# Kernel tuning notes

Hardware: AMD Instinct MI355X
Metric: run time of the kernel (lower is better)

The kernel has to match this reference:

```python
"""Hybrid bidirectional encoder layer (DEPTH layers) applied to two request groups with shared weights.

Per layer (sandwich RMSNorm + adaLN shift/scale/gate from the conditioning vector c around every sub-layer):
  1. half-step SwiGLU FFN (residual weight 1/2)
  2. parallel token mixing on one normalised input: ONE combined input projection whose columns are split into
     [MLA q-latent | MLA kv-latent | MLA shared rotary key | RG-LRU x-branch | RG-LRU gelu-gate branch |
      attention merge gate | LRU merge gate]; branch A = multi-head latent attention (bidirectional),
     branch B = centred short conv + bidirectional RG-LRU; each branch projected to D_MODEL, merged by
     per-channel sigmoid gates, then ONE output projection
  3. half-step SwiGLU FFN (residual weight 1/2)
Inputs : x_prompt (BATCH, SEQ, D_MODEL), x_sample (DEC_BATCH, DEC_SEQ, D_MODEL),
         c_prompt (BATCH, D_MODEL), c_sample (DEC_BATCH, D_MODEL), weights stacked over DEPTH.
Outputs: (y_prompt (BATCH, SEQ, D_MODEL), y_sample (DEC_BATCH, DEC_SEQ, D_MODEL)).
"""
import jax, jax.numpy as jnp
from jax import lax

D_MODEL = 1024
BATCH = 16
SEQ = 2048
DEPTH = 1
DEC_BATCH = 16
DEC_SEQ = 4096

N_HEADS = 8
QK_NOPE_DIM = 64
QK_ROPE_DIM = 32
QK_DIM = QK_NOPE_DIM + QK_ROPE_DIM
V_HEAD_DIM = 64
Q_LORA_RANK = 256
KV_LORA_RANK = 128
ATTN_WIDTH = N_HEADS * V_HEAD_DIM
ROPE_THETA = 10000.0
Q_BLOCK = 128
LRU_WIDTH = D_MODEL
LRU_BLOCKS = 8
LRU_BLOCK_DIM = LRU_WIDTH // LRU_BLOCKS
CONV_WIDTH = 4
LRU_C = 8.0
N_DIRECTIONS = 2
D_FF = 2816
FFN_RESIDUAL = 0.5
N_SUBLAYERS = 3
EPS = 1e-6
SPLIT_POINTS = (
    Q_LORA_RANK,
    Q_LORA_RANK + KV_LORA_RANK,
    Q_LORA_RANK + KV_LORA_RANK + QK_ROPE_DIM,
    Q_LORA_RANK + KV_LORA_RANK + QK_ROPE_DIM + LRU_WIDTH,
    Q_LORA_RANK + KV_LORA_RANK + QK_ROPE_DIM + 2 * LRU_WIDTH,
    Q_LORA_RANK + KV_LORA_RANK + QK_ROPE_DIM + 2 * LRU_WIDTH + D_MODEL,
)
COMBINED_WIDTH = Q_LORA_RANK + KV_LORA_RANK + QK_ROPE_DIM + 2 * LRU_WIDTH + 2 * D_MODEL


def rmsnorm(x, g):
    xf = x.astype(jnp.float32)
    y = xf * lax.rsqrt(jnp.mean(xf * xf, axis=-1, keepdims=True) + EPS)
    return (y * g.astype(jnp.float32)).astype(x.dtype)


def rope_tables(seq_len):
    inv = 1.0 / (ROPE_THETA ** (jnp.arange(0, QK_ROPE_DIM, 2, dtype=jnp.float32) / QK_ROPE_DIM))
    ang = jnp.arange(seq_len, dtype=jnp.float32)[:, None] * inv[None, :]
    return jnp.cos(ang), jnp.sin(ang)


def apply_rope(x, cos, sin):
    x1, x2 = jnp.split(x.astype(jnp.float32), 2, axis=-1)
    c = cos[None, :, None, :]
    s = sin[None, :, None, :]
    return jnp.concatenate([x1 * c - x2 * s, x2 * c + x1 * s], axis=-1).astype(x.dtype)


def swiglu(h, w_gu, w_down):
    g, u = jnp.split(h @ w_gu, 2, axis=-1)
    return (jax.nn.silu(g) * u) @ w_down


def bidir_attention(q, k, v):
    b, s = q.shape[0], q.shape[1]
    nb = s // Q_BLOCK
    qb = q.reshape(b, nb, Q_BLOCK, N_HEADS, QK_DIM).transpose(1, 0, 2, 3, 4)
    scale = QK_DIM ** -0.5

    def one_block(qblk):
        sc = jnp.einsum("bqhd,bkhd->bhqk", qblk, k, preferred_element_type=jnp.float32) * scale
        p = jax.nn.softmax(sc, axis=-1)
        return jnp.einsum("bhqk,bkhd->bqhd", p.astype(v.dtype), v)

    o = lax.map(one_block, qb)
    return o.transpose(1, 0, 2, 3, 4).reshape(b, s, ATTN_WIDTH)


def mla_branch(c_q, c_kv, k_rope, cos, sin, g_q_norm, g_kv_norm, w_q_b, w_kv_b, w_attn_o):
    b, s = c_q.shape[0], c_q.shape[1]
    q = (rmsnorm(c_q, g_q_norm) @ w_q_b).reshape(b, s, N_HEADS, QK_DIM)
    q = jnp.concatenate([q[..., :QK_NOPE_DIM], apply_rope(q[..., QK_NOPE_DIM:], cos, sin)], axis=-1)
    kv = (rmsnorm(c_kv, g_kv_norm) @ w_kv_b).reshape(b, s, N_HEADS, QK_NOPE_DIM + V_HEAD_DIM)
    k_nope, v = kv[..., :QK_NOPE_DIM], kv[..., QK_NOPE_DIM:]
    k_r = apply_rope(k_rope[:, :, None, :], cos, sin)
    k = jnp.concatenate([k_nope, jnp.broadcast_to(k_r, (b, s, N_HEADS, QK_ROPE_DIM))], axis=-1)
    return bidir_attention(q, k, v) @ w_attn_o


def centred_depthwise_conv(x, w, bias):
    s = x.shape[1]
    left = (CONV_WIDTH - 1) // 2
    right = CONV_WIDTH - 1 - left
    xp = jnp.pad(x, ((0, 0), (left, right), (0, 0)))
    out = bias + xp[:, 0:s, :] * w[0]
    for j in range(1, CONV_WIDTH):
        out = out + xp[:, j:j + s, :] * w[j]
    return out


def block_diag_linear(x, w, bias):
    b, s = x.shape[0], x.shape[1]
    xb = x.reshape(b, s, LRU_BLOCKS, LRU_BLOCK_DIM)
    return jnp.einsum("bsnd,nde->bsne", xb, w).reshape(b, s, LRU_WIDTH) + bias


def rglru_direction(x, w_a, b_a, w_i, b_i, lam, reverse):
    r = jax.nn.sigmoid(block_diag_linear(x, w_a, b_a).astype(jnp.float32))
    i = jax.nn.sigmoid(block_diag_linear(x, w_i, b_i).astype(jnp.float32))
    log_a = -LRU_C * r * jax.nn.softplus(-lam.astype(jnp.float32))
    a = jnp.exp(log_a)
    u = jnp.sqrt(-jnp.expm1(2.0 * log_a)) * (i * x.astype(jnp.float32))

    def combine(e1, e2):
        a1, b1 = e1
        a2, b2 = e2
        return a1 * a2, a2 * b1 + b2

    _, h = lax.associative_scan(combine, (a, u), axis=1, reverse=reverse)
    return h


def encoder_layer(x, c, cos, sin, w_ada, b_ada, g_pre, g_post, w_ffn1_gu, w_ffn1_down, w_in,
                  g_q_norm, g_kv_norm, w_q_b, w_kv_b, w_attn_o, conv_w, conv_b,
                  lru_w_a, lru_b_a, lru_w_i, lru_b_i, lru_lambda, w_lru_o, w_out,
                  w_ffn2_gu, w_ffn2_down):
    b = x.shape[0]
    mod = (jax.nn.silu(c) @ w_ada + b_ada).reshape(b, N_SUBLAYERS, 3, D_MODEL)
    shift = mod[:, :, 0, None, :]
    scl = mod[:, :, 1, None, :]
    gate = mod[:, :, 2, None, :]

    h = rmsnorm(x, g_pre[0]) * (1.0 + scl[:, 0]) + shift[:, 0]
    f = rmsnorm(swiglu(h, w_ffn1_gu, w_ffn1_down), g_post[0])
    x = x + FFN_RESIDUAL * gate[:, 0] * f

    h = rmsnorm(x, g_pre[1]) * (1.0 + scl[:, 1]) + shift[:, 1]
    z = h @ w_in
    c_q, c_kv, k_rope, x_lru, y_lru, g_att, g_lru = jnp.split(z, SPLIT_POINTS, axis=-1)
    o_att = mla_branch(c_q, c_kv, k_rope, cos, sin, g_q_norm, g_kv_norm, w_q_b, w_kv_b, w_attn_o)
    xc = centred_depthwise_conv(x_lru, conv_w, conv_b)
    h_lru = (rglru_direction(xc, lru_w_a[0], lru_b_a[0], lru_w_i[0], lru_b_i[0], lru_lambda[0], False)
             + rglru_direction(xc, lru_w_a[1], lru_b_a[1], lru_w_i[1], lru_b_i[1], lru_lambda[1], True))
    o_lru = (h_lru.astype(x.dtype) * jax.nn.gelu(y_lru)) @ w_lru_o
    merged = jax.nn.sigmoid(g_att) * o_att + jax.nn.sigmoid(g_lru) * o_lru
    m = rmsnorm(merged @ w_out, g_post[1])
    x = x + gate[:, 1] * m

    h = rmsnorm(x, g_pre[2]) * (1.0 + scl[:, 2]) + shift[:, 2]
    f = rmsnorm(swiglu(h, w_ffn2_gu, w_ffn2_down), g_post[2])
    return x + FFN_RESIDUAL * gate[:, 2] * f


def setup_inputs(seed: int = 0) -> dict:
    key = jax.random.key(seed)
    ks = jax.random.split(key, 32)
    f32 = jnp.float32

    def normal(k, shape, scale):
        return jax.random.normal(k, shape, f32) * scale

    u = jax.random.uniform(ks[24], (DEPTH, N_DIRECTIONS, LRU_WIDTH), f32, minval=0.9, maxval=0.999)
    a_base = u ** (1.0 / LRU_C)
    lru_lambda = jnp.log(a_base) - jnp.log1p(-a_base)
    return {
        "x_prompt": normal(ks[0], (BATCH, SEQ, D_MODEL), 1.0),
        "x_sample": normal(ks[1], (DEC_BATCH, DEC_SEQ, D_MODEL), 1.0),
        "c_prompt": normal(ks[2], (BATCH, D_MODEL), 1.0),
        "c_sample": normal(ks[3], (DEC_BATCH, D_MODEL), 1.0),
        "w_ada": normal(ks[4], (DEPTH, D_MODEL, N_SUBLAYERS * 3 * D_MODEL), 0.5 * D_MODEL ** -0.5),
        "b_ada": normal(ks[5], (DEPTH, N_SUBLAYERS * 3 * D_MODEL), 0.02),
        "g_pre": 1.0 + normal(ks[6], (DEPTH, N_SUBLAYERS, D_MODEL), 0.05),
        "g_post": 1.0 + normal(ks[7], (DEPTH, N_SUBLAYERS, D_MODEL), 0.05),
        "w_ffn1_gu": normal(ks[8], (DEPTH, D_MODEL, 2 * D_FF), D_MODEL ** -0.5),
        "w_ffn1_down": normal(ks[9], (DEPTH, D_FF, D_MODEL), D_FF ** -0.5),
        "w_in": normal(ks[10], (DEPTH, D_MODEL, COMBINED_WIDTH), D_MODEL ** -0.5),
        "g_q_norm": 1.0 + normal(ks[11], (DEPTH, Q_LORA_RANK), 0.05),
        "g_kv_norm": 1.0 + normal(ks[12], (DEPTH, KV_LORA_RANK), 0.05),
        "w_q_b": normal(ks[13], (DEPTH, Q_LORA_RANK, N_HEADS * QK_DIM), Q_LORA_RANK ** -0.5),
        "w_kv_b": normal(ks[14], (DEPTH, KV_LORA_RANK, N_HEADS * (QK_NOPE_DIM + V_HEAD_DIM)), KV_LORA_RANK ** -0.5),
        "w_attn_o": normal(ks[15], (DEPTH, ATTN_WIDTH, D_MODEL), ATTN_WIDTH ** -0.5),
        "conv_w": normal(ks[16], (DEPTH, CONV_WIDTH, LRU_WIDTH), CONV_WIDTH ** -0.5),
        "conv_b": normal(ks[17], (DEPTH, LRU_WIDTH), 0.02),
        "lru_w_a": normal(ks[18], (DEPTH, N_DIRECTIONS, LRU_BLOCKS, LRU_BLOCK_DIM, LRU_BLOCK_DIM), LRU_BLOCK_DIM ** -0.5),
        "lru_b_a": normal(ks[19], (DEPTH, N_DIRECTIONS, LRU_WIDTH), 0.1),
        "lru_w_i": normal(ks[20], (DEPTH, N_DIRECTIONS, LRU_BLOCKS, LRU_BLOCK_DIM, LRU_BLOCK_DIM), LRU_BLOCK_DIM ** -0.5),
        "lru_b_i": normal(ks[21], (DEPTH, N_DIRECTIONS, LRU_WIDTH), 0.1),
        "lru_lambda": lru_lambda,
        "w_lru_o": normal(ks[22], (DEPTH, LRU_WIDTH, D_MODEL), LRU_WIDTH ** -0.5),
        "w_out": normal(ks[23], (DEPTH, D_MODEL, D_MODEL), D_MODEL ** -0.5),
        "w_ffn2_gu": normal(ks[25], (DEPTH, D_MODEL, 2 * D_FF), D_MODEL ** -0.5),
        "w_ffn2_down": normal(ks[26], (DEPTH, D_FF, D_MODEL), D_FF ** -0.5),
    }


def reference(x_prompt, x_sample, c_prompt, c_sample, w_ada, b_ada, g_pre, g_post, w_ffn1_gu,
              w_ffn1_down, w_in, g_q_norm, g_kv_norm, w_q_b, w_kv_b, w_attn_o, conv_w, conv_b,
              lru_w_a, lru_b_a, lru_w_i, lru_b_i, lru_lambda, w_lru_o, w_out, w_ffn2_gu, w_ffn2_down):
    cos_p, sin_p = rope_tables(x_prompt.shape[1])
    cos_s, sin_s = rope_tables(x_sample.shape[1])
    y_prompt = x_prompt
    y_sample = x_sample
    for l in range(DEPTH):
        layer_params = (w_ada[l], b_ada[l], g_pre[l], g_post[l], w_ffn1_gu[l], w_ffn1_down[l], w_in[l],
                        g_q_norm[l], g_kv_norm[l], w_q_b[l], w_kv_b[l], w_attn_o[l], conv_w[l], conv_b[l],
                        lru_w_a[l], lru_b_a[l], lru_w_i[l], lru_b_i[l], lru_lambda[l], w_lru_o[l], w_out[l],
                        w_ffn2_gu[l], w_ffn2_down[l])
        y_prompt = encoder_layer(y_prompt, c_prompt, cos_p, sin_p, *layer_params)
        y_sample = encoder_layer(y_sample, c_sample, cos_s, sin_s, *layer_params)
    return (y_prompt, y_sample)
```

## Files before the change

kernel.hip:

```cpp
#include <hip/hip_runtime.h>
#include <hip/hip_cooperative_groups.h>
#include <cstdio>
#include <cstdint>
namespace cg = cooperative_groups;
#ifndef MK_SP2_ALL
#define MK_SP2_ALL false
#endif

#define LAS __attribute__((address_space(3)))
typedef unsigned short bf16_t;
typedef short bf16x8 __attribute__((ext_vector_type(8)));
typedef short v4i16_t __attribute__((ext_vector_type(4)));
typedef float f32x4 __attribute__((ext_vector_type(4)));
typedef float f32x2 __attribute__((ext_vector_type(2)));
typedef unsigned u32x4 __attribute__((ext_vector_type(4)));
typedef unsigned u32x2 __attribute__((ext_vector_type(2)));

constexpr int D = 1024, DFF = 2816, TP = 32768, TS = 65536, T = TP + TS, SP = 2048, SS = 4096;
constexpr int NQ = 768, NKV = 512;
constexpr float EPS = 1e-6f;
constexpr int NTHREADS = 512, NWAVES = 8;

constexpr size_t KiB = 1024, MiB = 1024 * 1024;
constexpr size_t WS_WGU1 = 0, WS_WDN1 = 11 * MiB, WS_WINA = 16 * MiB + 512 * KiB, WS_WINB = 21 * MiB + 512 * KiB, WS_WQKV = 25 * MiB + 512 * KiB,
// ... 277 lines not shown
            for (int m = 0; m < 4; ++m) {
                const size_t off = (size_t)(row0 + ai * HALF + m * 16) * D + col0;
#pragma unroll
                for (int bj = 0; bj < 2; ++bj) {
                    const u32x4 gw = *(const u32x4*)(gate + off + bj * HALF);
                    const f32x4 v0 = acc[ai][bj][m][0], v1 = acc[ai][bj][m][1];
                    float r[8];
                    r[0] = lo_bf(gw.x) * v0[0]; r[1] = hi_bf(gw.x) * v0[1]; r[2] = lo_bf(gw.y) * v0[2]; r[3] = hi_bf(gw.y) * v0[3];
                    r[4] = lo_bf(gw.z) * v1[0]; r[5] = hi_bf(gw.z) * v1[1]; r[6] = lo_bf(gw.w) * v1[2]; r[7] = hi_bf(gw.w) * v1[3];
                    if (ADD) {
                        const u32x4 aw = *(const u32x4*)(add + off + bj * HALF);
                        r[0] += lo_bf(aw.x); r[1] += hi_bf(aw.x); r[2] += lo_bf(aw.y); r[3] += hi_bf(aw.y);
                        r[4] += lo_bf(aw.z); r[5] += hi_bf(aw.z); r[6] += lo_bf(aw.w); r[7] += hi_bf(aw.w);
                    }
                    u32x4 w; w.x = pk_bf16(r[0], r[1]); w.y = pk_bf16(r[2], r[3]); w.z = pk_bf16(r[4], r[5]); w.w = pk_bf16(r[6], r[7]);
                    *(u32x4*)(out + off + bj * HALF) = w;
                }
                asm volatile("" ::: "memory");
            }
    }
};
struct EpiQKV {
    static constexpr bool PERM = true;
    bf16_t* Q; bf16_t* Kn; const float* stats;
    __device__ __forceinline__ void operator()(const f32x4 (&acc)[2][2][4][2], const Unit& u, int wr, int wc, int fr, int fq) const {
        const int row0 = u.pm * BM + wr * 64 + fr;
        const int sel = u.pn < 3 ? 0 : 1;
        bf16_t* dst = Q; int ld = NQ, ctile = u.pn * BM;
        if (u.pn >= 3) { dst = Kn; ld = NKV; ctile = ((u.pn - 3) & 1) * BM; if (u.pn >= 5) dst += (size_t)T * NKV; }
        const int col0 = ctile + wc * 32 + 8 * fq;
#pragma unroll
        for (int ai = 0; ai < 2; ++ai)
#pragma unroll
            for (int m = 0; m < 4; ++m) {
                const int row = row0 + ai * HALF + m * 16;
                const float rs = stats[2 * row + sel];
                bf16_t* rowp = dst + (size_t)row * ld + col0;
#pragma unroll
                for (int bj = 0; bj < 2; ++bj) {
                    const f32x4 v0 = acc[ai][bj][m][0] * rs, v1 = acc[ai][bj][m][1] * rs;
                    u32x4 w; w.x = pk_bf16(v0[0], v0[1]); w.y = pk_bf16(v0[2], v0[3]); w.z = pk_bf16(v1[0], v1[1]); w.w = pk_bf16(v1[2], v1[3]);
                    *(u32x4*)(rowp + bj * HALF) = w;
                }
                asm volatile("" ::: "memory");
            }
    }
};
}

struct TJob { const float* src; const float* scale; bf16_t* dst; int ldsrc, K, lddst, dstk0, nrb, map, nbatch, sbs, dbs; };
__device__ __forceinline__ int srccol(int map, int rb) {
    const int r = rb * 32;
    switch (map) {
        case 1: { const int pn = r >> 8, w = r & 255; return w < 128 ? 128 * pn + w : DFF + 128 * pn + (w - 128); }
        case 2: { if (r < 416) return r; if (r < 512) return -1; return r - 96; }
        case 3: return 2464 + r;
        case 4: { const int v = r >= 512 ? 1 : 0; const int rr = r & 511; return (rr >> 6) * 128 + (rr & 63) + 64 * v; }
        default: return r;
    }
}
constexpr int NJOBS = 15;
__device__ __forceinline__ TJob get_job(const Params& p, int j) {
    TJob t; t.scale = nullptr; t.dstk0 = 0; t.map = 0; t.nbatch = 1; t.sbs = 0; t.dbs = 0;
    unsigned char* ws = p.ws;
    switch (j) {
        case 0:  t.src = p.in[8];  t.dst = (bf16_t*)(ws + WS_WGU1); t.ldsrc = 2 * DFF; t.K = D; t.lddst = D; t.nrb = 176; t.map = 1; break;
        case 1:  t.src = p.in[9];  t.dst = (bf16_t*)(ws + WS_WDN1); t.ldsrc = D; t.K = DFF; t.lddst = DFF; t.nrb = 32; break;
        case 2:  t.src = p.in[10]; t.dst = (bf16_t*)(ws + WS_WINA); t.ldsrc = 4512; t.K = D; t.lddst = D; t.nrb = 80; t.map = 2; break;
// ... 114 lines not shown
#pragma unroll
            for (int j = 0; j < 4; ++j) { const f32x4 g = *(const f32x4*)(gate + 4 * lane + 256 * j), q = *(const f32x4*)(gp + 4 * lane + 256 * j);
                v[j] = v[j] + g * (f[j] * rs * q);
                *(f32x4*)(p.out + (size_t)row * D + 4 * lane + 256 * j) = v[j]; }
        }
        if (HAS_H) {
            float ss = 0.f;
#pragma unroll
            for (int j = 0; j < 4; ++j) ss += (v[j].x * v[j].x + v[j].y * v[j].y) + (v[j].z * v[j].z + v[j].w * v[j].w);
            const float rs = 1.0f / sqrtf(wave_sum(ss) * (1.0f / D) + EPS);
            const float* sh = mod + b * 9216 + sn * 3072; const float* scl = sh + 1024; const float* gq = p.in[6] + sn * D;
#pragma unroll
            for (int j = 0; j < 4; ++j) { const f32x4 a = *(const f32x4*)(sh + 4 * lane + 256 * j), s = *(const f32x4*)(scl + 4 * lane + 256 * j), q = *(const f32x4*)(gq + 4 * lane + 256 * j);
                const f32x4 h = (v[j] * rs * q) * (s + 1.0f) + a;
                u32x2 w; w.x = pk_bf16(h.x, h.y); w.y = pk_bf16(h.z, h.w);
                *(u32x2*)(H + (size_t)row * D + 4 * lane + 256 * j) = w; }
        }
    }
}

__device__ __forceinline__ void phase_stats(const Params& p) {
    const int tid = threadIdx.x, lane = tid & 63, wave = tid >> 6;
    const int gw = blockIdx.x * NWAVES + wave, NGW = gridDim.x * NWAVES;
    const bf16_t* ZQ = (const bf16_t*)(p.ws + WS_ZQ);
    float* stats = (float*)(p.ws + WS_STATS); bf16_t* KR = (bf16_t*)(p.ws + WS_KR);
    const float* rc = (const float*)(p.ws + WS_ROPE); const float* rsn = rc + SS * 16;
    for (int row = gw; row < T; row += NGW) {
        const u32x4 w = *(const u32x4*)(ZQ + (size_t)row * 512 + 8 * lane);
        float x[8] = {lo_bf(w.x), hi_bf(w.x), lo_bf(w.y), hi_bf(w.y), lo_bf(w.z), hi_bf(w.z), lo_bf(w.w), hi_bf(w.w)};
        float ss = 0.f;
#pragma unroll
        for (int e = 0; e < 8; ++e) ss += x[e] * x[e];
        const float sq = wave_sum(lane < 32 ? ss : 0.f), skv = wave_sum((lane >= 32 && lane < 48) ? ss : 0.f);
        if (lane == 0) { f32x2 st; st.x = 1.0f / sqrtf(sq * (1.0f / 256.0f) + EPS); st.y = 1.0f / sqrtf(skv * (1.0f / 128.0f) + EPS); *(f32x2*)(stats + 2 * row) = st; }
        float y[8];
#pragma unroll
        for (int e = 0; e < 8; ++e) y[e] = __shfl_xor(x[e], 2);
        if (lane >= 48 && lane < 52) {
            const int pos = row_pos(row), i0 = 8 * (lane & 1);
            const f32x4 c0 = *(const f32x4*)(rc + pos * 16 + i0), c1 = *(const f32x4*)(rc + pos * 16 + i0 + 4);
            const f32x4 s0 = *(const f32x4*)(rsn + pos * 16 + i0), s1 = *(const f32x4*)(rsn + pos * 16 + i0 + 4);
            const float c[8] = {c0.x, c0.y, c0.z, c0.w, c1.x, c1.y, c1.z, c1.w}, s[8] = {s0.x, s0.y, s0.z, s0.w, s1.x, s1.y, s1.z, s1.w};
            float o[8];
            const bool first = lane < 50;
#pragma unroll
            for (int e = 0; e < 8; ++e) o[e] = first ? (x[e] * c[e] - y[e] * s[e]) : (x[e] * c[e] + y[e] * s[e]);
            u32x4 ow; ow.x = pk_bf16(o[0], o[1]); ow.y = pk_bf16(o[2], o[3]); ow.z = pk_bf16(o[4], o[5]); ow.w = pk_bf16(o[6], o[7]);
            *(u32x4*)(KR + (size_t)row * 32 + 8 * (lane - 48)) = ow;
        }
    }
}

constexpr int XC_PITCH = 272;
__device__ __forceinline__ void phase_lru(const Params& p, LAS unsigned char* lds) {
    const int tid = threadIdx.x, lane = tid & 63, wave = __builtin_amdgcn_readfirstlane(tid >> 6), g = lane >> 4, lc = lane & 15;
    const bf16_t* XL = (const bf16_t*)(p.ws + WS_XL); bf16_t* GY = (bf16_t*)(p.ws + WS_GY); bf16_t* HF = (bf16_t*)(p.ws + WS_F);
    const bf16_t* WG = (const bf16_t*)(p.ws + WS_WG);
    for (int item = blockIdx.x; item < 256; item += gridDim.x) {
        int gb, n;
        if (item < 128) { gb = 16 + (item >> 3); n = item & 7; } else { gb = (item - 128) >> 3; n = item & 7; }
        const int S = gb < 16 ? SP : SS; const int row0 = gb < 16 ? gb * SP : TP + (gb - 16) * SS;
        const int nch = S >> 6;
        const int tr = tid >> 4, cgp = (tid & 15) * 8, c0 = 128 * n + cgp;
        float cw[4][8], cb[8];
#pragma unroll
        for (int j = 0; j < 4; ++j) { const f32x4 a = *(const f32x4*)(p.in[16] + j * D + c0), b = *(const f32x4*)(p.in[16] + j * D + c0 + 4);
            cw[j][0] = a.x; cw[j][1] = a.y; cw[j][2] = a.z; cw[j][3] = a.w; cw[j][4] = b.x; cw[j][5] = b.y; cw[j][6] = b.z; cw[j][7] = b.w; }
        { const f32x4 a = *(const f32x4*)(p.in[17] + c0), b = *(const f32x4*)(p.in[17] + c0 + 4);
            cb[0] = a.x; cb[1] = a.y; cb[2] = a.z; cb[3] = a.w; cb[4] = b.x; cb[5] = b.y; cb[6] = b.z; cb[7] = b.w; }
        const int ch = 128 * n + 16 * wave + lc;
        for (int d = 0; d < 2; ++d) {
            bf16x8 Ba[4], Bi[4];
            { const bf16_t* wa = WG + (size_t)((d * 8 + n) * 2 + 0) * 16384 + (size_t)(16 * wave + lc) * 128 + 8 * g; const bf16_t* wi = wa + 16384;
#pragma unroll
              for (int ks = 0; ks < 4; ++ks) { Ba[ks] = *(const bf16x8*)(wa + 32 * ks); Bi[ks] = *(const bf16x8*)(wi + 32 * ks); } }
            const float ba = p.in[19][d * D + ch], bi = p.in[21][d * D + ch];
            const float lam = p.in[22][d * D + ch];
            const float c8 = -8.0f * log1pf(expf(-lam));
            float carry = 0.f;
            u32x4 pw[2][4];
#define LRU_PREFETCH(CI) do { const int _cc = d ? (nch - 1 - (CI)) : (CI); _Pragma("unroll") for (int hf = 0; hf < 2; ++hf) _Pragma("unroll") for (int j = 0; j < 4; ++j) { \
                const int tt = _cc * 64 + tr + 32 * hf + j - 1; pw[hf][j] = (tt >= 0 && tt < S) ? *(const u32x4*)(XL + (size_t)(row0 + tt) * D + c0) : (u32x4){0u, 0u, 0u, 0u}; } } while (0)
            LRU_PREFETCH(0);
            for (int ci = 0; ci < nch; ++ci) {
                const int cc = d ? (nch - 1 - ci) : ci, t0 = cc * 64;
                __syncthreads();
#pragma unroll
                for (int hf = 0; hf < 2; ++hf) {
                    const int tl = tr + 32 * hf;
                    float a[8];
#pragma unroll
                    for (int e = 0; e < 8; ++e) a[e] = cb[e];
#pragma unroll
                    for (int j = 0; j < 4; ++j) { const u32x4 w = pw[hf][j];
                        a[0] += cw[j][0] * lo_bf(w.x); a[1] += cw[j][1] * hi_bf(w.x); a[2] += cw[j][2] * lo_bf(w.y); a[3] += cw[j][3] * hi_bf(w.y);
                        a[4] += cw[j][4] * lo_bf(w.z); a[5] += cw[j][5] * hi_bf(w.z); a[6] += cw[j][6] * lo_bf(w.w); a[7] += cw[j][7] * hi_bf(w.w); }
                    u32x4 o; o.x = pk_bf16(a[0], a[1]); o.y = pk_bf16(a[2], a[3]); o.z = pk_bf16(a[4], a[5]); o.w = pk_bf16(a[6], a[7]);
                    *(LAS u32x4*)(lds + tl * XC_PITCH + cgp * 2) = o;
                }
                __syncthreads();
                if (ci + 1 < nch) LRU_PREFETCH(ci + 1);
                float hfv[4][4], gyv[4][4];
                if (d == 1) {
#pragma unroll
                    for (int mt = 0; mt < 4; ++mt)
#pragma unroll
                        for (int j = 0; j < 4; ++j) { const size_t off = (size_t)(row0 + t0 + 16 * mt + 4 * g + j) * D + ch; hfv[mt][j] = bf2f(HF[off]); gyv[mt][j] = bf2f(GY[off]); }
                }
                f32x4 aa[4], ai[4];
#pragma unroll
                for (int mt = 0; mt < 4; ++mt) { aa[mt] = (f32x4){0.f, 0.f, 0.f, 0.f}; ai[mt] = (f32x4){0.f, 0.f, 0.f, 0.f}; }
#pragma unroll
                for (int ks = 0; ks < 4; ++ks)
#pragma unroll
                    for (int mt = 0; mt < 4; ++mt) { const bf16x8 A = *(const LAS bf16x8*)(lds + (16 * mt + lc) * XC_PITCH + (32 * ks + 8 * g) * 2);
                        aa[mt] = __builtin_amdgcn_mfma_f32_16x16x32_bf16(A, Ba[ks], aa[mt], 0, 0, 0);
                        ai[mt] = __builtin_amdgcn_mfma_f32_16x16x32_bf16(A, Bi[ks], ai[mt], 0, 0, 0); }
#pragma unroll
                for (int mt = 0; mt < 4; ++mt)
#pragma unroll
                    for (int j = 0; j < 4; ++j) {
                        const float xcv = bf2f(*(const LAS bf16_t*)(lds + (16 * mt + 4 * g + j) * XC_PITCH + (16 * wave + lc) * 2));
                        const float r = fsigmoid(aa[mt][j] + ba), ig = fsigmoid(ai[mt][j] + bi);
                        const float la = c8 * r;
                        const float av = fexp(la), om = (1.0f - av) * (1.0f + av);
                        aa[mt][j] = av; ai[mt][j] = sqrtf(om) * (ig * xcv);
                    }
                if (d == 0) {
#pragma unroll
                    for (int mt = 0; mt < 4; ++mt) {
                        float P = 1.f, Hh = 0.f, pl[4], hl[4];
#pragma unroll
                        for (int j = 0; j < 4; ++j) { Hh = aa[mt][j] * Hh + ai[mt][j]; P *= aa[mt][j]; hl[j] = Hh; pl[j] = P; }
                        float A = P, Hs = Hh;
                        { const float A1 = __shfl_up(A, 16), H1 = __shfl_up(Hs, 16); if (g >= 1) { Hs = A * H1 + Hs; A = A * A1; } }
                        { const float A2 = __shfl_up(A, 32), H2 = __shfl_up(Hs, 32); if (g >= 2) { Hs = A * H2 + Hs; A = A * A2; } }
                        float Aex = __shfl_up(A, 16), Hex = __shfl_up(Hs, 16); if (g == 0) { Aex = 1.f; Hex = 0.f; }
                        const float cin = Aex * carry + Hex;
                        const float At = __shfl(A, 48 + lc), Ht = __shfl(Hs, 48 + lc);
                        carry = At * carry + Ht;
#pragma unroll
                        for (int j = 0; j < 4; ++j) { const float h = hl[j] + pl[j] * cin;
                            HF[(size_t)(row0 + t0 + 16 * mt + 4 * g + j) * D + ch] = (bf16_t)(pk_bf16(h, 0.f) & 0xffffu); }
                    }
                } else {
#pragma unroll
                    for (int mt = 3; mt >= 0; --mt) {
                        float P = 1.f, Hh = 0.f, pl[4], hl[4];
#pragma unroll
                        for (int j = 3; j >= 0; --j) { Hh = aa[mt][j] * Hh + ai[mt][j]; P *= aa[mt][j]; hl[j] = Hh; pl[j] = P; }
                        float A = P, Hs = Hh;
                        { const float A1 = __shfl_down(A, 16), H1 = __shfl_down(Hs, 16); if (g <= 2) { Hs = A * H1 + Hs; A = A * A1; } }
                        { const float A2 = __shfl_down(A, 32), H2 = __shfl_down(Hs, 32); if (g <= 1) { Hs = A * H2 + Hs; A = A * A2; } }
                        float Aex = __shfl_down(A, 16), Hex = __shfl_down(Hs, 16); if (g == 3) { Aex = 1.f; Hex = 0.f; }
                        const float cin = Aex * carry + Hex;
                        const float At = __shfl(A, lc), Ht = __shfl(Hs, lc);
                        carry = At * carry + Ht;
#pragma unroll
                        for (int j = 0; j < 4; ++j) { const float h = hl[j] + pl[j] * cin;
                            const size_t off = (size_t)(row0 + t0 + 16 * mt + 4 * g + j) * D + ch;
                            const float o = (hfv[mt][j] + h) * gyv[mt][j];
                            GY[off] = (bf16_t)(pk_bf16(o, 0.f) & 0xffffu); }
                    }
                }
            }
        }
        __syncthreads();
    }
}

constexpr int AK_PITCH = 208, AV_PITCH = 160, AK_BYTES = 64 * AK_PITCH, AV_BYTES = 64 * AV_PITCH, ABUF = AK_BYTES + AV_BYTES;
__device__ __forceinline__ void phase_attn(const Params& p, LAS unsigned char* lds) {
    const int tid = threadIdx.x, lane = tid & 63, wave = __builtin_amdgcn_readfirstlane(tid >> 6), g = lane >> 4, lc = lane & 15;
    const bf16_t* Q = (const bf16_t*)(p.ws + WS_F); const bf16_t* KN = (const bf16_t*)(p.ws + WS_XL); const bf16_t* V = KN + (size_t)T * NKV;
    const bf16_t* KR = (const bf16_t*)(p.ws + WS_KR); bf16_t* O = (bf16_t*)(p.ws + WS_ZQ);
    const float csc = 0.10206207261596577f * 1.4426950408889634f;
    const int srow = tid >> 3, sch = tid & 7;
    const int rrow = (tid & 255) >> 2, rch = tid & 3;
    const int vtr = (4 * g + (lc >> 2)) * AV_PITCH + (4 * (lc & 3)) * 2;
    for (int unit = blockIdx.x; unit < 3072; unit += gridDim.x) {
        int gb, h, qt, S, row0;
        if (unit < 2048) { gb = 16 + (unit >> 7); h = (unit & 127) >> 4; qt = unit & 15; S = SS; row0 = TP + (gb - 16) * SS; }
        else { const int u2 = unit - 2048; gb = u2 >> 6; h = (u2 & 63) >> 3; qt = u2 & 7; S = SP; row0 = gb * SP; }
        const int nkt = S >> 6;
        const int qrow = row0 + 256 * qt + 32 * wave;
// ... 10 lines not shown
            const float cc[8] = {c0.x, c0.y, c0.z, c0.w, c1.x, c1.y, c1.z, c1.w}, sn[8] = {s0.x, s0.y, s0.z, s0.w, s1.x, s1.y, s1.z, s1.w};
            const u32x4 mine = __builtin_bit_cast(u32x4, qf[q2][2]);
            u32x4 oth; oth.x = __shfl_xor(mine.x, 32); oth.y = __shfl_xor(mine.y, 32); oth.z = __shfl_xor(mine.z, 32); oth.w = __shfl_xor(mine.w, 32);
            const float xm[8] = {lo_bf(mine.x), hi_bf(mine.x), lo_bf(mine.y), hi_bf(mine.y), lo_bf(mine.z), hi_bf(mine.z), lo_bf(mine.w), hi_bf(mine.w)};
            const float xo[8] = {lo_bf(oth.x), hi_bf(oth.x), lo_bf(oth.y), hi_bf(oth.y), lo_bf(oth.z), hi_bf(oth.z), lo_bf(oth.w), hi_bf(oth.w)};
            float o[8];
#pragma unroll
            for (int e = 0; e < 8; ++e) o[e] = g < 2 ? (xm[e] * cc[e] - xo[e] * sn[e]) : (xm[e] * cc[e] + xo[e] * sn[e]);
            u32x4 w; w.x = pk_bf16(o[0], o[1]); w.y = pk_bf16(o[2], o[3]); w.z = pk_bf16(o[4], o[5]); w.w = pk_bf16(o[6], o[7]);
            qf[q2][2] = __builtin_bit_cast(bf16x8, w);
        }
        f32x4 oacc[4][2];
#pragma unroll
        for (int dt = 0; dt < 4; ++dt) { oacc[dt][0] = (f32x4){0.f, 0.f, 0.f, 0.f}; oacc[dt][1] = (f32x4){0.f, 0.f, 0.f, 0.f}; }
        float mrun[2] = {-1e30f, -1e30f}, lrun[2] = {0.f, 0.f};
        u32x4 gk, gr, gv;
        gk = *(const u32x4*)(KN + (size_t)(row0 + srow) * NKV + 64 * h + 8 * sch);
        gv = *(const u32x4*)(V + (size_t)(row0 + srow) * NKV + 64 * h + 8 * sch);
        gr = *(const u32x4*)(KR + (size_t)(row0 + rrow) * 32 + 8 * rch);
        __syncthreads();
        *(LAS u32x4*)(lds + srow * AK_PITCH + sch * 16) = gk;
        *(LAS u32x4*)(lds + AK_BYTES + srow * AV_PITCH + sch * 16) = gv;
        if (tid < 256) *(LAS u32x4*)(lds + rrow * AK_PITCH + 128 + rch * 16) = gr;
        __syncthreads();
        for (int kt = 0; kt < nkt; ++kt) {
            LAS unsigned char* kb = lds + (kt & 1) * ABUF; LAS unsigned char* vb = kb + AK_BYTES;
            LAS unsigned char* nb = lds + ((kt + 1) & 1) * ABUF;
            const bool more = kt + 1 < nkt;
            if (more) { const int kr0 = row0 + 64 * (kt + 1);
                gk = *(const u32x4*)(KN + (size_t)(kr0 + srow) * NKV + 64 * h + 8 * sch);
                gv = *(const u32x4*)(V + (size_t)(kr0 + srow) * NKV + 64 * h + 8 * sch);
                gr = *(const u32x4*)(KR + (size_t)(kr0 + rrow) * 32 + 8 * rch); }
            f32x4 sacc[4][2];
#pragma unroll
            for (int k4 = 0; k4 < 4; ++k4) { sacc[k4][0] = (f32x4){0.f, 0.f, 0.f, 0.f}; sacc[k4][1] = (f32x4){0.f, 0.f, 0.f, 0.f}; }
#pragma unroll
            for (int ks = 0; ks < 3; ++ks)
#pragma unroll
                for (int k4 = 0; k4 < 4; ++k4) { const bf16x8 kf = *(const LAS bf16x8*)(kb + (16 * k4 + lc) * AK_PITCH + (32 * ks + 8 * g) * 2);
                    sacc[k4][0] = __builtin_amdgcn_mfma_f32_16x16x32_bf16(kf, qf[0][ks], sacc[k4][0], 0, 0, 0);
                    sacc[k4][1] = __builtin_amdgcn_mfma_f32_16x16x32_bf16(kf, qf[1][ks], sacc[k4][1], 0, 0, 0); }
            bf16x8 pf[2][2];
#pragma unroll
            for (int q2 = 0; q2 < 2; ++q2) {
                float mx = sacc[0][q2][0];
#pragma unroll
                for (int k4 = 0; k4 < 4; ++k4)
#pragma unroll
                    for (int j = 0; j < 4; ++j) mx = fmaxf(mx, sacc[k4][q2][j]);
                mx = fmaxf(mx, __shfl_xor(mx, 16)); mx = fmaxf(mx, __shfl_xor(mx, 32));
                const float mnew = fmaxf(mrun[q2], mx * csc);
                const float alpha = __builtin_amdgcn_exp2f(mrun[q2] - mnew);
                mrun[q2] = mnew;
                float ps = 0.f; float pv[4][4];
#pragma unroll
                for (int k4 = 0; k4 < 4; ++k4)
#pragma unroll
                    for (int j = 0; j < 4; ++j) { const float e = __builtin_amdgcn_exp2f(sacc[k4][q2][j] * csc - mnew); pv[k4][j] = e; ps += e; }
                lrun[q2] = lrun[q2] * alpha + ps;
#pragma unroll
                for (int dt = 0; dt < 4; ++dt) oacc[dt][q2] *= alpha;
#pragma unroll
                for (int kk = 0; kk < 2; ++kk) {
                    u32x4 w; w.x = pk_bf16(pv[2 * kk][0], pv[2 * kk][1]); w.y = pk_bf16(pv[2 * kk][2], pv[2 * kk][3]);
                    w.z = pk_bf16(pv[2 * kk + 1][0], pv[2 * kk + 1][1]); w.w = pk_bf16(pv[2 * kk + 1][2], pv[2 * kk + 1][3]);
                    pf[q2][kk] = __builtin_bit_cast(bf16x8, w);
                }
            }
#pragma unroll
            for (int kk = 0; kk < 2; ++kk)
#pragma unroll
                for (int dt = 0; dt < 4; ++dt) {
                    const v4i16_t lo = __builtin_amdgcn_ds_read_tr16_b64_v4i16((LAS v4i16_t*)(vb + vtr + (32 * kk) * AV_PITCH + 32 * dt));
                    const v4i16_t hi = __builtin_amdgcn_ds_read_tr16_b64_v4i16((LAS v4i16_t*)(vb + vtr + (32 * kk + 16) * AV_PITCH + 32 * dt));
                    const bf16x8 vf = {lo[0], lo[1], lo[2], lo[3], hi[0], hi[1], hi[2], hi[3]};
                    oacc[dt][0] = __builtin_amdgcn_mfma_f32_16x16x32_bf16(vf, pf[0][kk], oacc[dt][0], 0, 0, 0);
                    oacc[dt][1] = __builtin_amdgcn_mfma_f32_16x16x32_bf16(vf, pf[1][kk], oacc[dt][1], 0, 0, 0);
                }
            if (more) {
                *(LAS u32x4*)(nb + srow * AK_PITCH + sch * 16) = gk;
                *(LAS u32x4*)(nb + AK_BYTES + srow * AV_PITCH + sch * 16) = gv;
                if (tid < 256) *(LAS u32x4*)(nb + rrow * AK_PITCH + 128 + rch * 16) = gr;
            }
            __syncthreads();
        }
#pragma unroll
        for (int q2 = 0; q2 < 2; ++q2) {
            float l = lrun[q2]; l += __shfl_xor(l, 16); l += __shfl_xor(l, 32);
            const float inv = 1.0f / l;
#pragma unroll
            for (int dt = 0; dt < 4; ++dt) { const f32x4 o = oacc[dt][q2] * inv;
                u32x2 w; w.x = pk_bf16(o[0], o[1]); w.y = pk_bf16(o[2], o[3]);
                *(u32x2*)(O + (size_t)(qrow + 16 * q2 + lc) * 512 + 64 * h + 16 * dt + 4 * g) = w; }
        }
    }
    __syncthreads();
}

#define XB_TMO      128
#define XB_XCNT(j)  (256  + 64 * (j))
#define XB_XSUB(j)  (1280 + 64 * (j))
#define XB_XGEN(j)  (2304 + 64 * (j))
#define XB_TOP      3328
#define XB_TOPGEN   3392
#define XCD_BAR_WORDS 3456
#define XB_SPIN_CAP (1u << 18)

__device__ __forceinline__ unsigned xb_ld(unsigned* p)              { return __hip_atomic_load(p, __ATOMIC_RELAXED, __HIP_MEMORY_SCOPE_AGENT); }
// ... 88 lines not shown
            pg8::EpiSwiglu E{ACT, DFF}; \
            GEMM_PHASE(pg8::EpiSwiglu, lds, g, S, E); \
        } \
        SEAM(pb); \
        if (IN((pb) + 1)) { \
            pg8::Gemm g{ACT, (const bf16_t*)(ws + ((ffn) ? WS_WDN2 : WS_WDN1)), DFF, DFF}; pg8::StaticOrder S; S.init(T, D, G, bid); \
            pg8::EpiAct<0> E{Fb, D, 0}; \
            GEMM_PHASE(pg8::EpiAct<0>, lds, g, S, E); \
        } \
        SEAM((pb) + 1); } while (0)
    FFN_PHASES(0, 2);
        if (IN(4)) phase_rows<true, true>(p, 0, 1, 0.5f, true);
        SEAM(4);
        if (IN(5)) {
            pg8::Gemm g{Hb, (const bf16_t*)(ws + WS_WINA), D, D}; pg8::StaticOrder S; S.init(T, 2560, G, bid);
            pg8::EpiWinA E{ZQ, XL, GY};
            GEMM_PHASE(pg8::EpiWinA, lds, g, S, E);
        }
        SEAM(5);
        if (IN(6)) { phase_stats(p); phase_lru(p, lds); }
        SEAM(6);
        if (IN(7)) {
            pg8::Gemm g{ZQ, (const bf16_t*)(ws + WS_WQKV), 512, 384}; pg8::StaticOrder S; S.init(T, 1792, G, bid);
            pg8::EpiQKV E{Fb, XL, (const float*)(ws + WS_STATS)};
            GEMM_PHASE2(pg8::EpiQKV, lds, g, S, E);
        }
        SEAM(7);
        if (IN(8)) phase_attn(p, lds);
        SEAM(8);
        if (IN(9)) {
            pg8::Gemm g{Hb, (const bf16_t*)(ws + WS_WINB), D, D}; pg8::StaticOrder S; S.init(T, 2048, G, bid);
            pg8::EpiWinB E{Fb, XL};
            GEMM_PHASE(pg8::EpiWinB, lds, g, S, E);
        }
        SEAM(9);
        if (IN(10)) {
            { pg8::Gemm g{ZQ, (const bf16_t*)(ws + WS_WAO), 512, 512}; pg8::StaticOrder S; S.init(T, D, G, bid);
              pg8::EpiGate<false> E{Fb, nullptr, Fb};
              GEMM_PHASE(pg8::EpiGate<false>, lds, g, S, E); }
            { pg8::Gemm g{GY, (const bf16_t*)(ws + WS_WLO), D, D}; pg8::StaticOrder S; S.init(T, D, G, bid);
              pg8::EpiGate<true> E{XL, Fb, XL};
              GEMM_PHASE(pg8::EpiGate<true>, lds, g, S, E); }
        }
        SEAM(10);
        if (IN(11)) {
            pg8::Gemm g{XL, (const bf16_t*)(ws + WS_WOUT), D, D}; pg8::StaticOrder S; S.init(T, D, G, bid);
            pg8::EpiAct<0> E{Fb, D, 0};
// ... 39 lines not shown
```

Baseline: 7.873 ms.

## Prenormalize latents in place, deepen attention KV prefetch, bpermute LRU scan

Measured after the change: 7.624 ms. -3.2%, faster.

```diff
diff --git a/kernel.hip b/kernel.hip
--- a/kernel.hip
+++ b/kernel.hip
@@ -323,28 +323,12 @@
 };
 struct EpiQKV {
     static constexpr bool PERM = true;
-    bf16_t* Q; bf16_t* Kn; const float* stats;
+    bf16_t* Q; bf16_t* Kn;
     __device__ __forceinline__ void operator()(const f32x4 (&acc)[2][2][4][2], const Unit& u, int wr, int wc, int fr, int fq) const {
-        const int row0 = u.pm * BM + wr * 64 + fr;
-        const int sel = u.pn < 3 ? 0 : 1;
-        bf16_t* dst = Q; int ld = NQ, ctile = u.pn * BM;
-        if (u.pn >= 3) { dst = Kn; ld = NKV; ctile = ((u.pn - 3) & 1) * BM; if (u.pn >= 5) dst += (size_t)T * NKV; }
-        const int col0 = ctile + wc * 32 + 8 * fq;
-#pragma unroll
-        for (int ai = 0; ai < 2; ++ai)
-#pragma unroll
-            for (int m = 0; m < 4; ++m) {
-                const int row = row0 + ai * HALF + m * 16;
-                const float rs = stats[2 * row + sel];
-                bf16_t* rowp = dst + (size_t)row * ld + col0;
-#pragma unroll
-                for (int bj = 0; bj < 2; ++bj) {
-                    const f32x4 v0 = acc[ai][bj][m][0] * rs, v1 = acc[ai][bj][m][1] * rs;
-                    u32x4 w; w.x = pk_bf16(v0[0], v0[1]); w.y = pk_bf16(v0[2], v0[3]); w.z = pk_bf16(v1[0], v1[1]); w.w = pk_bf16(v1[2], v1[3]);
-                    *(u32x4*)(rowp + bj * HALF) = w;
-                }
-                asm volatile("" ::: "memory");
-            }
+        size_t boff = 0; if (u.pn >= 3) boff += (size_t)((const char*)Kn - (const char*)Q); if (u.pn >= 5) boff += (size_t)T * NKV * 2;
+        bf16_t* dst = (bf16_t*)((char*)Q + boff);
+        int ld = NQ, ctile = u.pn * BM; if (u.pn >= 3) { ld = NKV; ctile = ((u.pn - 3) & 1) * BM; }
+        store_tile_bf16(acc, dst, ld, u.pm * BM + wr * 64 + fr, ctile + wc * 32 + 8 * fq, 0);
     }
 };
 }
@@ -505,8 +489,8 @@
 __device__ __forceinline__ void phase_stats(const Params& p) {
     const int tid = threadIdx.x, lane = tid & 63, wave = tid >> 6;
     const int gw = blockIdx.x * NWAVES + wave, NGW = gridDim.x * NWAVES;
-    const bf16_t* ZQ = (const bf16_t*)(p.ws + WS_ZQ);
-    float* stats = (float*)(p.ws + WS_STATS); bf16_t* KR = (bf16_t*)(p.ws + WS_KR);
+    bf16_t* ZQ = (bf16_t*)(p.ws + WS_ZQ);
+    bf16_t* KR = (bf16_t*)(p.ws + WS_KR);
     const float* rc = (const float*)(p.ws + WS_ROPE); const float* rsn = rc + SS * 16;
     for (int row = gw; row < T; row += NGW) {
         const u32x4 w = *(const u32x4*)(ZQ + (size_t)row * 512 + 8 * lane);
@@ -515,7 +499,12 @@
 #pragma unroll
         for (int e = 0; e < 8; ++e) ss += x[e] * x[e];
         const float sq = wave_sum(lane < 32 ? ss : 0.f), skv = wave_sum((lane >= 32 && lane < 48) ? ss : 0.f);
-        if (lane == 0) { f32x2 st; st.x = 1.0f / sqrtf(sq * (1.0f / 256.0f) + EPS); st.y = 1.0f / sqrtf(skv * (1.0f / 128.0f) + EPS); *(f32x2*)(stats + 2 * row) = st; }
+        {
+            const float rq = 1.0f / sqrtf(sq * (1.0f / 256.0f) + EPS), rkv = 1.0f / sqrtf(skv * (1.0f / 128.0f) + EPS);
+            if (lane < 48) { const float r = lane < 32 ? rq : rkv;
+                u32x4 o; o.x = pk_bf16(x[0] * r, x[1] * r); o.y = pk_bf16(x[2] * r, x[3] * r); o.z = pk_bf16(x[4] * r, x[5] * r); o.w = pk_bf16(x[6] * r, x[7] * r);
+                *(u32x4*)(ZQ + (size_t)row * 512 + 8 * lane) = o; }
+        }
         float y[8];
 #pragma unroll
         for (int e = 0; e < 8; ++e) y[e] = __shfl_xor(x[e], 2);
@@ -560,6 +549,9 @@
             const float ba = p.in[19][d * D + ch], bi = p.in[21][d * D + ch];
             const float lam = p.in[22][d * D + ch];
             const float c8 = -8.0f * log1pf(expf(-lam));
+#define BPERM(addr, v) __builtin_bit_cast(float, __builtin_amdgcn_ds_bpermute((addr), __builtin_bit_cast(int, (v))))
+            const int bx16 = (lane ^ 16) << 2, bx32 = (lane ^ 32) << 2;
+            const bool s1 = d ? !(g & 1) : (g & 1), s2 = d ? !(g >> 1) : (g >> 1);
             float carry = 0.f;
             u32x4 pw[2][4];
 #define LRU_PREFETCH(CI) do { const int _cc = d ? (nch - 1 - (CI)) : (CI); _Pragma("unroll") for (int hf = 0; hf < 2; ++hf) _Pragma("unroll") for (int j = 0; j < 4; ++j) { \
@@ -585,10 +577,11 @@
                 if (ci + 1 < nch) LRU_PREFETCH(ci + 1);
                 float hfv[4][4], gyv[4][4];
                 if (d == 1) {
+                    const bf16_t* const hfi = HF + (size_t)(row0 + t0 + 4 * g) * D + ch; const bf16_t* const gyi = GY + (size_t)(row0 + t0 + 4 * g) * D + ch;
 #pragma unroll
                     for (int mt = 0; mt < 4; ++mt)
 #pragma unroll
-                        for (int j = 0; j < 4; ++j) { const size_t off = (size_t)(row0 + t0 + 16 * mt + 4 * g + j) * D + ch; hfv[mt][j] = bf2f(HF[off]); gyv[mt][j] = bf2f(GY[off]); }
+                        for (int j = 0; j < 4; ++j) { hfv[mt][j] = bf2f(hfi[(16 * mt + j) * D]); gyv[mt][j] = bf2f(gyi[(16 * mt + j) * D]); }
                 }
                 f32x4 aa[4], ai[4];
 #pragma unroll
@@ -607,43 +600,43 @@
                         const float r = fsigmoid(aa[mt][j] + ba), ig = fsigmoid(ai[mt][j] + bi);
                         const float la = c8 * r;
                         const float av = fexp(la), om = (1.0f - av) * (1.0f + av);
-                        aa[mt][j] = av; ai[mt][j] = sqrtf(om) * (ig * xcv);
+                        aa[mt][j] = av; ai[mt][j] = __builtin_amdgcn_sqrtf(om) * (ig * xcv);
                     }
+#define LRU_COMBINE() \
+                        const float A1 = BPERM(bx16, A), H1 = BPERM(bx16, Hs); \
+                        const float PA = A * A1, PH = s1 ? (A * H1 + Hs) : (A1 * Hs + H1); \
+                        const float exA = s1 ? A1 : 1.f, exH = s1 ? H1 : 0.f; \
+                        const float A2 = BPERM(bx32, PA), H2 = BPERM(bx32, PH); \
+                        const float TA = PA * A2, TH = s2 ? (PA * H2 + PH) : (A2 * PH + H2); \
+                        const float Aex = s2 ? A2 * exA : exA, Hex = s2 ? (exA * H2 + exH) : exH; \
+                        const float cin = Aex * carry + Hex; \
+                        carry = TA * carry + TH;
+                bf16_t* const hfo = HF + (size_t)(row0 + t0 + 4 * g) * D + ch;
                 if (d == 0) {
 #pragma unroll
                     for (int mt = 0; mt < 4; ++mt) {
                         float P = 1.f, Hh = 0.f, pl[4], hl[4];
 #pragma unroll
                         for (int j = 0; j < 4; ++j) { Hh = aa[mt][j] * Hh + ai[mt][j]; P *= aa[mt][j]; hl[j] = Hh; pl[j] = P; }
-                        float A = P, Hs = Hh;
-                        { const float A1 = __shfl_up(A, 16), H1 = __shfl_up(Hs, 16); if (g >= 1) { Hs = A * H1 + Hs; A = A * A1; } }
-                        { const float A2 = __shfl_up(A, 32), H2 = __shfl_up(Hs, 32); if (g >= 2) { Hs = A * H2 + Hs; A = A * A2; } }
-                        float Aex = __shfl_up(A, 16), Hex = __shfl_up(Hs, 16); if (g == 0) { Aex = 1.f; Hex = 0.f; }
-                        const float cin = Aex * carry + Hex;
-                        const float At = __shfl(A, 48 + lc), Ht = __shfl(Hs, 48 + lc);
-                        carry = At * carry + Ht;
+                        const float A = P, Hs = Hh;
+                        LRU_COMBINE()
 #pragma unroll
                         for (int j = 0; j < 4; ++j) { const float h = hl[j] + pl[j] * cin;
-                            HF[(size_t)(row0 + t0 + 16 * mt + 4 * g + j) * D + ch] = (bf16_t)(pk_bf16(h, 0.f) & 0xffffu); }
+                            hfo[(16 * mt + j) * D] = (bf16_t)(pk_bf16(h, 0.f) & 0xffffu); }
                     }
                 } else {
+                    bf16_t* const gyo = GY + (size_t)(row0 + t0 + 4 * g) * D + ch;
 #pragma unroll
                     for (int mt = 3; mt >= 0; --mt) {
                         float P = 1.f, Hh = 0.f, pl[4], hl[4];
 #pragma unroll
                         for (int j = 3; j >= 0; --j) { Hh = aa[mt][j] * Hh + ai[mt][j]; P *= aa[mt][j]; hl[j] = Hh; pl[j] = P; }
-                        float A = P, Hs = Hh;
-                        { const float A1 = __shfl_down(A, 16), H1 = __shfl_down(Hs, 16); if (g <= 2) { Hs = A * H1 + Hs; A = A * A1; } }
-                        { const float A2 = __shfl_down(A, 32), H2 = __shfl_down(Hs, 32); if (g <= 1) { Hs = A * H2 + Hs; A = A * A2; } }
-                        float Aex = __shfl_down(A, 16), Hex = __shfl_down(Hs, 16); if (g == 3) { Aex = 1.f; Hex = 0.f; }
-                        const float cin = Aex * carry + Hex;
-                        const float At = __shfl(A, lc), Ht = __shfl(Hs, lc);
-                        carry = At * carry + Ht;
+                        const float A = P, Hs = Hh;
+                        LRU_COMBINE()
 #pragma unroll
                         for (int j = 0; j < 4; ++j) { const float h = hl[j] + pl[j] * cin;
-                            const size_t off = (size_t)(row0 + t0 + 16 * mt + 4 * g + j) * D + ch;
                             const float o = (hfv[mt][j] + h) * gyv[mt][j];
-                            GY[off] = (bf16_t)(pk_bf16(o, 0.f) & 0xffffu); }
+                            gyo[(16 * mt + j) * D] = (bf16_t)(pk_bf16(o, 0.f) & 0xffffu); }
                     }
                 }
             }
@@ -700,68 +693,79 @@
         *(LAS u32x4*)(lds + srow * AK_PITCH + sch * 16) = gk;
         *(LAS u32x4*)(lds + AK_BYTES + srow * AV_PITCH + sch * 16) = gv;
         if (tid < 256) *(LAS u32x4*)(lds + rrow * AK_PITCH + 128 + rch * 16) = gr;
+        u32x4 gk2, gr2, gv2;
+        gk = *(const u32x4*)(KN + (size_t)(row0 + 64 + srow) * NKV + 64 * h + 8 * sch);
+        gv = *(const u32x4*)(V + (size_t)(row0 + 64 + srow) * NKV + 64 * h + 8 * sch);
+        gr = *(const u32x4*)(KR + (size_t)(row0 + 64 + rrow) * 32 + 8 * rch);
+        gk2 = *(const u32x4*)(KN + (size_t)(row0 + 128 + srow) * NKV + 64 * h + 8 * sch);
+        gv2 = *(const u32x4*)(V + (size_t)(row0 + 128 + srow) * NKV + 64 * h + 8 * sch);
+        gr2 = *(const u32x4*)(KR + (size_t)(row0 + 128 + rrow) * 32 + 8 * rch);
         __syncthreads();
-        for (int kt = 0; kt < nkt; ++kt) {
-            LAS unsigned char* kb = lds + (kt & 1) * ABUF; LAS unsigned char* vb = kb + AK_BYTES;
-            LAS unsigned char* nb = lds + ((kt + 1) & 1) * ABUF;
-            const bool more = kt + 1 < nkt;
-            if (more) { const int kr0 = row0 + 64 * (kt + 1);
-                gk = *(const u32x4*)(KN + (size_t)(kr0 + srow) * NKV + 64 * h + 8 * sch);
-                gv = *(const u32x4*)(V + (size_t)(kr0 + srow) * NKV + 64 * h + 8 * sch);
-                gr = *(const u32x4*)(KR + (size_t)(kr0 + rrow) * 32 + 8 * rch); }
-            f32x4 sacc[4][2];
-#pragma unroll
-            for (int k4 = 0; k4 < 4; ++k4) { sacc[k4][0] = (f32x4){0.f, 0.f, 0.f, 0.f}; sacc[k4][1] = (f32x4){0.f, 0.f, 0.f, 0.f}; }
-#pragma unroll
-            for (int ks = 0; ks < 3; ++ks)
-#pragma unroll
-                for (int k4 = 0; k4 < 4; ++k4) { const bf16x8 kf = *(const LAS bf16x8*)(kb + (16 * k4 + lc) * AK_PITCH + (32 * ks + 8 * g) * 2);
-                    sacc[k4][0] = __builtin_amdgcn_mfma_f32_16x16x32_bf16(kf, qf[0][ks], sacc[k4][0], 0, 0, 0);
-                    sacc[k4][1] = __builtin_amdgcn_mfma_f32_16x16x32_bf16(kf, qf[1][ks], sacc[k4][1], 0, 0, 0); }
-            bf16x8 pf[2][2];
-#pragma unroll
-            for (int q2 = 0; q2 < 2; ++q2) {
-                float mx = sacc[0][q2][0];
-#pragma unroll
-                for (int k4 = 0; k4 < 4; ++k4)
-#pragma unroll
-                    for (int j = 0; j < 4; ++j) mx = fmaxf(mx, sacc[k4][q2][j]);
-                mx = fmaxf(mx, __shfl_xor(mx, 16)); mx = fmaxf(mx, __shfl_xor(mx, 32));
-                const float mnew = fmaxf(mrun[q2], mx * csc);
-                const float alpha = __builtin_amdgcn_exp2f(mrun[q2] - mnew);
-                mrun[q2] = mnew;
-                float ps = 0.f; float pv[4][4];
-#pragma unroll
-                for (int k4 = 0; k4 < 4; ++k4)
-#pragma unroll
-                    for (int j = 0; j < 4; ++j) { const float e = __builtin_amdgcn_exp2f(sacc[k4][q2][j] * csc - mnew); pv[k4][j] = e; ps += e; }
-                lrun[q2] = lrun[q2] * alpha + ps;
-#pragma unroll
-                for (int dt = 0; dt < 4; ++dt) oacc[dt][q2] *= alpha;
-#pragma unroll
-                for (int kk = 0; kk < 2; ++kk) {
-                    u32x4 w; w.x = pk_bf16(pv[2 * kk][0], pv[2 * kk][1]); w.y = pk_bf16(pv[2 * kk][2], pv[2 * kk][3]);
-                    w.z = pk_bf16(pv[2 * kk + 1][0], pv[2 * kk + 1][1]); w.w = pk_bf16(pv[2 * kk + 1][2], pv[2 * kk + 1][3]);
-                    pf[q2][kk] = __builtin_bit_cast(bf16x8, w);
-                }
-            }
-#pragma unroll
-            for (int kk = 0; kk < 2; ++kk)
-#pragma unroll
-                for (int dt = 0; dt < 4; ++dt) {
-                    const v4i16_t lo = __builtin_amdgcn_ds_read_tr16_b64_v4i16((LAS v4i16_t*)(vb + vtr + (32 * kk) * AV_PITCH + 32 * dt));
-                    const v4i16_t hi = __builtin_amdgcn_ds_read_tr16_b64_v4i16((LAS v4i16_t*)(vb + vtr + (32 * kk + 16) * AV_PITCH + 32 * dt));
-                    const bf16x8 vf = {lo[0], lo[1], lo[2], lo[3], hi[0], hi[1], hi[2], hi[3]};
-                    oacc[dt][0] = __builtin_amdgcn_mfma_f32_16x16x32_bf16(vf, pf[0][kk], oacc[dt][0], 0, 0, 0);
-                    oacc[dt][1] = __builtin_amdgcn_mfma_f32_16x16x32_bf16(vf, pf[1][kk], oacc[dt][1], 0, 0, 0);
-                }
-            if (more) {
-                *(LAS u32x4*)(nb + srow * AK_PITCH + sch * 16) = gk;
-                *(LAS u32x4*)(nb + AK_BYTES + srow * AV_PITCH + sch * 16) = gv;
-                if (tid < 256) *(LAS u32x4*)(nb + rrow * AK_PITCH + 128 + rch * 16) = gr;
-            }
-            __syncthreads();
-        }
+#define ATT_BODY(kt, GK, GR, GV) do { \
+            LAS unsigned char* kb = lds + ((kt) & 1) * ABUF; LAS unsigned char* vb = kb + AK_BYTES; \
+            LAS unsigned char* nb = lds + (((kt) + 1) & 1) * ABUF; \
+            const bool more = (kt) + 1 < nkt; \
+ \
+            f32x4 sacc[4][2]; \
+            _Pragma("unroll") \
+            for (int k4 = 0; k4 < 4; ++k4) { sacc[k4][0] = (f32x4){0.f, 0.f, 0.f, 0.f}; sacc[k4][1] = (f32x4){0.f, 0.f, 0.f, 0.f}; } \
+            _Pragma("unroll") \
+            for (int ks = 0; ks < 3; ++ks) \
+            _Pragma("unroll") \
+                for (int k4 = 0; k4 < 4; ++k4) { const bf16x8 kf = *(const LAS bf16x8*)(kb + (16 * k4 + lc) * AK_PITCH + (32 * ks + 8 * g) * 2); \
+                    sacc[k4][0] = __builtin_amdgcn_mfma_f32_16x16x32_bf16(kf, qf[0][ks], sacc[k4][0], 0, 0, 0); \
+                    sacc[k4][1] = __builtin_amdgcn_mfma_f32_16x16x32_bf16(kf, qf[1][ks], sacc[k4][1], 0, 0, 0); } \
+            bf16x8 pf[2][2]; \
+            _Pragma("unroll") \
+            for (int q2 = 0; q2 < 2; ++q2) { \
+                float mx = sacc[0][q2][0]; \
+            _Pragma("unroll") \
+                for (int k4 = 0; k4 < 4; ++k4) \
+            _Pragma("unroll") \
+                    for (int j = 0; j < 4; ++j) mx = fmaxf(mx, sacc[k4][q2][j]); \
+                mx = fmaxf(mx, __shfl_xor(mx, 16)); mx = fmaxf(mx, __shfl_xor(mx, 32)); \
+                const float mnew = fmaxf(mrun[q2], mx * csc); \
+                const float alpha = __builtin_amdgcn_exp2f(mrun[q2] - mnew); \
+                mrun[q2] = mnew; \
+                float ps = 0.f; float pv[4][4]; \
+            _Pragma("unroll") \
+                for (int k4 = 0; k4 < 4; ++k4) \
+            _Pragma("unroll") \
+                    for (int j = 0; j < 4; ++j) { const float e = __builtin_amdgcn_exp2f(sacc[k4][q2][j] * csc - mnew); pv[k4][j] = e; ps += e; } \
+                lrun[q2] = lrun[q2] * alpha + ps; \
+            _Pragma("unroll") \
+                for (int dt = 0; dt < 4; ++dt) oacc[dt][q2] *= alpha; \
+            _Pragma("unroll") \
+                for (int kk = 0; kk < 2; ++kk) { \
+                    u32x4 w; w.x = pk_bf16(pv[2 * kk][0], pv[2 * kk][1]); w.y = pk_bf16(pv[2 * kk][2], pv[2 * kk][3]); \
+                    w.z = pk_bf16(pv[2 * kk + 1][0], pv[2 * kk + 1][1]); w.w = pk_bf16(pv[2 * kk + 1][2], pv[2 * kk + 1][3]); \
+                    pf[q2][kk] = __builtin_bit_cast(bf16x8, w); \
+                } \
+            } \
+ \
+            _Pragma("unroll") \
+            for (int kk = 0; kk < 2; ++kk) \
+            _Pragma("unroll") \
+                for (int dt = 0; dt < 4; ++dt) { \
+                    const v4i16_t lo = __builtin_amdgcn_ds_read_tr16_b64_v4i16((LAS v4i16_t*)(vb + vtr + (32 * kk) * AV_PITCH + 32 * dt)); \
+                    const v4i16_t hi = __builtin_amdgcn_ds_read_tr16_b64_v4i16((LAS v4i16_t*)(vb + vtr + (32 * kk + 16) * AV_PITCH + 32 * dt)); \
+                    const bf16x8 vf = {lo[0], lo[1], lo[2], lo[3], hi[0], hi[1], hi[2], hi[3]}; \
+                    oacc[dt][0] = __builtin_amdgcn_mfma_f32_16x16x32_bf16(vf, pf[0][kk], oacc[dt][0], 0, 0, 0); \
+                    oacc[dt][1] = __builtin_amdgcn_mfma_f32_16x16x32_bf16(vf, pf[1][kk], oacc[dt][1], 0, 0, 0); \
+                } \
+            if (more) { \
+                *(LAS u32x4*)(nb + srow * AK_PITCH + sch * 16) = GK; \
+                *(LAS u32x4*)(nb + AK_BYTES + srow * AV_PITCH + sch * 16) = GV; \
+                if (tid < 256) *(LAS u32x4*)(nb + rrow * AK_PITCH + 128 + rch * 16) = GR; \
+            } \
+            if ((kt) + 3 < nkt) { const int kr0 = row0 + 64 * ((kt) + 3); \
+                GK = *(const u32x4*)(KN + (size_t)(kr0 + srow) * NKV + 64 * h + 8 * sch); \
+                GV = *(const u32x4*)(V + (size_t)(kr0 + srow) * NKV + 64 * h + 8 * sch); \
+                GR = *(const u32x4*)(KR + (size_t)(kr0 + rrow) * 32 + 8 * rch); } \
+            __syncthreads(); \
+        } while (0)
+        for (int kt2 = 0; kt2 < nkt; kt2 += 2) { ATT_BODY(kt2, gk, gr, gv); ATT_BODY(kt2 + 1, gk2, gr2, gv2); }
+#undef ATT_BODY
 #pragma unroll
         for (int q2 = 0; q2 < 2; ++q2) {
             float l = lrun[q2]; l += __shfl_xor(l, 16); l += __shfl_xor(l, 32);
@@ -896,7 +900,7 @@
         SEAM(6);
         if (IN(7)) {
             pg8::Gemm g{ZQ, (const bf16_t*)(ws + WS_WQKV), 512, 384}; pg8::StaticOrder S; S.init(T, 1792, G, bid);
-            pg8::EpiQKV E{Fb, XL, (const float*)(ws + WS_STATS)};
+            pg8::EpiQKV E{Fb, XL};
             GEMM_PHASE2(pg8::EpiQKV, lds, g, S, E);
         }
         SEAM(7);
```
